# Kernel tuning notes

Hardware: AMD Instinct MI355X
Metric: run time of the kernel (lower is better)

Reference implementation:

```python
import math
import jax, jax.numpy as jnp
from jax import lax
import numpy as np

D_MODEL = 1024
BATCH = 2
SEQ = 8192
DEPTH = 1

SSD_EXPAND = 2
D_INNER = SSD_EXPAND * D_MODEL
SSD_HEAD_DIM = 64
SSD_HEADS = D_INNER // SSD_HEAD_DIM
SSD_GROUPS = 4
D_STATE = 128
CONV_WIDTH = 4
SSD_CHUNK = 128
D_XBC = D_INNER + 2 * SSD_GROUPS * D_STATE
DIFF_HEADS = 8
DIFF_HEAD_DIM = 64
DIFF_V_DIM = 2 * DIFF_HEAD_DIM
DIFF_QK = DIFF_HEADS * 2 * DIFF_HEAD_DIM
DIFF_V = DIFF_HEADS * DIFF_V_DIM
Q_BLOCK = 128
MEM_LEN = 256
MEM_HEADS = 4
MEM_HEAD_DIM = D_MODEL // MEM_HEADS
PEER_HEADS = 8
PEER_N_KEYS = 128
PEER_N_EXPERTS = PEER_N_KEYS * PEER_N_KEYS
PEER_D_KEY = 256
PEER_HALF = PEER_D_KEY // 2
PEER_TOPK = 16
PEER_BLOCK = 128
ALPHA = (2 * DEPTH) ** 0.25
BETA = (8 * DEPTH) ** -0.25
LN_EPS = 1e-5
RMS_EPS = 1e-5
D_IN_PROJ = D_INNER + D_XBC + SSD_HEADS + 2 * DIFF_QK + DIFF_V + 2 * D_MODEL


def _split_cols(h):
    sizes = (D_INNER, D_XBC, SSD_HEADS, DIFF_QK, DIFF_QK, DIFF_V, D_MODEL, D_MODEL)
    offs = np.cumsum(sizes)[:-1].tolist()
    return jnp.split(h, offs, axis=-1)


def layer_norm(x, g, b):
    xf = x.astype(jnp.float32)
    mu = jnp.mean(xf, axis=-1, keepdims=True)
    var = jnp.mean(jnp.square(xf - mu), axis=-1, keepdims=True)
    return ((xf - mu) * lax.rsqrt(var + LN_EPS) * g + b).astype(x.dtype)


def rms_norm(x, w):
    xf = x.astype(jnp.float32)
    xf = xf * lax.rsqrt(jnp.mean(jnp.square(xf), axis=-1, keepdims=True) + RMS_EPS)
    return (xf * w).astype(x.dtype)


def causal_dwconv(x, w, b):
    y = lax.conv_general_dilated(
        x, w[:, None, :], window_strides=(1,), padding=[(CONV_WIDTH - 1, 0)],
        dimension_numbers=("NWC", "WIO", "NWC"), feature_group_count=x.shape[-1])
    return y + b


def ssd_chunked(X, dtA, Bm, Cm):
    b, l, h, p = X.shape
    g, n = Bm.shape[2], Bm.shape[3]
    e = h // g
    c = l // SSD_CHUNK
    L = SSD_CHUNK
    X = X.reshape(b, c, L, g, e, p)
    A = dtA.astype(jnp.float32).reshape(b, c, L, g, e)
    Bm = Bm.reshape(b, c, L, g, n)
    Cm = Cm.reshape(b, c, L, g, n)
    Acs = jnp.cumsum(A, axis=2)
    AcsT = jnp.moveaxis(Acs, 2, -1)
    seg = AcsT[..., :, None] - AcsT[..., None, :]
    tril = jnp.tril(jnp.ones((L, L), dtype=bool))
    decay = jnp.exp(jnp.where(tril, seg, -jnp.inf))
    CB = jnp.einsum("bclgn,bcsgn->bcgls", Cm, Bm)
    M = CB[:, :, :, None] * decay
    y_diag = jnp.einsum("bcgels,bcsgep->bclgep", M, X)
    decay_states = jnp.exp(Acs[:, :, -1:] - Acs)
    states = jnp.einsum("bclgn,bclgep->bcgepn", Bm, X * decay_states[..., None])
    chunk_decay = jnp.exp(Acs[:, :, -1])

    def step(h_prev, inp):
        st, dec = inp
        return h_prev * dec[..., None, None] + st, h_prev

    h0 = jnp.zeros_like(states[:, 0])
    _, prev = lax.scan(step, h0, (jnp.moveaxis(states, 1, 0), jnp.moveaxis(chunk_decay, 1, 0)))
    prev = jnp.moveaxis(prev, 0, 1)
    y_off = jnp.einsum("bclgn,bcgepn->bclgep", Cm, prev) * jnp.exp(Acs)[..., None]
    return (y_diag + y_off).reshape(b, l, h, p)


def mamba2_branch(z, xbc, dt_raw, conv_w, conv_b, dt_bias, a_log, d_skip, norm_w):
    bsz, seq, _ = z.shape
    xbc = jax.nn.silu(causal_dwconv(xbc, conv_w, conv_b))
    xs, bm, cm = jnp.split(xbc, [D_INNER, D_INNER + SSD_GROUPS * D_STATE], axis=-1)
    dt = jax.nn.softplus(dt_raw.astype(jnp.float32) + dt_bias.astype(jnp.float32))
    a = -jnp.exp(a_log.astype(jnp.float32))
    xh = xs.reshape(bsz, seq, SSD_HEADS, SSD_HEAD_DIM)
    y = ssd_chunked(xh * dt[..., None], dt * a,
                    bm.reshape(bsz, seq, SSD_GROUPS, D_STATE),
                    cm.reshape(bsz, seq, SSD_GROUPS, D_STATE))
    y = y + d_skip[:, None] * xh
    y = y.reshape(bsz, seq, D_INNER) * jax.nn.silu(z)
    yg = y.astype(jnp.float32).reshape(bsz, seq, SSD_GROUPS, D_INNER // SSD_GROUPS)
    yg = yg * lax.rsqrt(jnp.mean(jnp.square(yg), axis=-1, keepdims=True) + RMS_EPS)
    return (yg.reshape(bsz, seq, D_INNER) * norm_w).astype(z.dtype)


def diff_attention(q, k, v, lam, lambda_init, subln_w):
    bsz, seq, _ = q.shape
    nb = seq // Q_BLOCK
    qb = q.reshape(bsz, nb, Q_BLOCK, DIFF_HEADS, 2, DIFF_HEAD_DIM).transpose(1, 0, 3, 4, 2, 5)
    qb = qb * (DIFF_HEAD_DIM ** -0.5)
    kt = k.reshape(bsz, seq, DIFF_HEADS, 2, DIFF_HEAD_DIM).transpose(0, 2, 3, 1, 4)
    vt = v.reshape(bsz, seq, DIFF_HEADS, DIFF_V_DIM).transpose(0, 2, 1, 3)
    key_pos = jnp.arange(seq)

    def one_block(args):
        qblk, blk = args
        s = jnp.einsum("bhmqd,bhmkd->bhmqk", qblk, kt).astype(jnp.float32)
        q_pos = blk * Q_BLOCK + jnp.arange(Q_BLOCK)
        s = jnp.where(key_pos[None, :] <= q_pos[:, None], s, -jnp.inf)
        p = jax.nn.softmax(s, axis=-1)
        att = p[:, :, 0] - lam * p[:, :, 1]
        return jnp.einsum("bhqk,bhkv->bhqv", att.astype(vt.dtype), vt)

    o = lax.map(one_block, (qb, jnp.arange(nb)))
    o = o.transpose(1, 0, 3, 2, 4).reshape(bsz, seq, DIFF_HEADS, DIFF_V_DIM)
    o = rms_norm(o, subln_w) * (1.0 - lambda_init)
    return o.reshape(bsz, seq, DIFF_V)


def memory_cross_attention(x, mem, wq, wk, wv, wo):
    bsz, seq, _ = x.shape
    m = mem.shape[1]
    q = (x @ wq).reshape(bsz, seq, MEM_HEADS, MEM_HEAD_DIM)
    k = (mem @ wk).reshape(bsz, m, MEM_HEADS, MEM_HEAD_DIM)
    v = (mem @ wv).reshape(bsz, m, MEM_HEADS, MEM_HEAD_DIM)
    s = jnp.einsum("bshd,bmhd->bhsm", q, k).astype(jnp.float32) * (MEM_HEAD_DIM ** -0.5)
    p = jax.nn.softmax(s, axis=-1).astype(x.dtype)
    o = jnp.einsum("bhsm,bmhd->bshd", p, v).reshape(bsz, seq, D_MODEL)
    return o @ wo


def peer_ffn(x, wq, sub_keys, peer_u, peer_v):
    bsz, seq, _ = x.shape
    q = (x @ wq).reshape(bsz, seq, PEER_HEADS, 2, PEER_HALF)
    s = jnp.einsum("bshtd,htkd->bshtk", q, sub_keys).astype(jnp.float32)
    top_s, top_i = lax.top_k(s, PEER_TOPK)
    cand_s = (top_s[..., 0, :, None] + top_s[..., 1, None, :]).reshape(bsz, seq, PEER_HEADS, PEER_TOPK * PEER_TOPK)
    cand_i = (top_i[..., 0, :, None] * PEER_N_KEYS + top_i[..., 1, None, :]).reshape(bsz, seq, PEER_HEADS, PEER_TOPK * PEER_TOPK)
    best_s, best_j = lax.top_k(cand_s, PEER_TOPK)
    idx = jnp.take_along_axis(cand_i, best_j, axis=-1)
    gate = jax.nn.softmax(best_s, axis=-1).astype(x.dtype)
    nb = seq // PEER_BLOCK

    def blockify(t):
        return t.reshape(bsz, nb, PEER_BLOCK, *t.shape[2:]).swapaxes(0, 1)

    def one_block(args):
        xb, ib, gb = args
        u = jnp.take(peer_u, ib, axis=0)
        hid = jnp.einsum("bqhkd,bqd->bqhk", u, xb)
        w = gb * jax.nn.gelu(hid, approximate=False)
        vv = jnp.take(peer_v, ib, axis=0)
        return jnp.einsum("bqhk,bqhkd->bqd", w, vv)

    y = lax.map(one_block, (blockify(x), blockify(idx), blockify(gate)))
    return y.swapaxes(0, 1).reshape(bsz, seq, D_MODEL)


def setup_inputs(seed: int = 0) -> dict:
    key = jax.random.key(seed)
    ks = iter(jax.random.split(key, 40))

    def nrm(shape, std):
        return jax.random.normal(next(ks), shape, jnp.float32) * std

    def near_one(shape):
        return 1.0 + 0.01 * jax.random.normal(next(ks), shape, jnp.float32)

    dt0 = jnp.exp(jax.random.uniform(next(ks), (DEPTH, SSD_HEADS), jnp.float32,
                                     math.log(1e-3), math.log(1e-1)))
    dt_bias = dt0 + jnp.log(-jnp.expm1(-dt0))
    a_log = jnp.log(jax.random.uniform(next(ks), (DEPTH, SSD_HEADS), jnp.float32, 1.0, 16.0))
    return {
        "x": nrm((BATCH, SEQ, D_MODEL), 1.0),
        "mem": nrm((BATCH, MEM_LEN, D_MODEL), 1.0),
        "w_in": nrm((DEPTH, D_MODEL, D_IN_PROJ), D_MODEL ** -0.5),
        "conv_w": nrm((DEPTH, CONV_WIDTH, D_XBC), CONV_WIDTH ** -0.5),
        "conv_b": nrm((DEPTH, D_XBC), 0.01),
        "dt_bias": dt_bias,
        "a_log": a_log,
        "d_skip": near_one((DEPTH, SSD_HEADS)),
        "ssd_norm_w": near_one((DEPTH, D_INNER)),
        "w_ssd_br": nrm((DEPTH, D_INNER, D_MODEL), D_INNER ** -0.5),
        "lam_q": nrm((DEPTH, 2, DIFF_HEAD_DIM), 0.1),
        "lam_k": nrm((DEPTH, 2, DIFF_HEAD_DIM), 0.1),
        "subln_w": near_one((DEPTH, DIFF_V_DIM)),
        "w_diff_br": nrm((DEPTH, DIFF_V, D_MODEL), DIFF_V ** -0.5),
        "gate_bias": nrm((DEPTH, 2, D_MODEL), 0.01),
        "w_o": nrm((DEPTH, D_MODEL, D_MODEL), BETA * D_MODEL ** -0.5),
        "ln1_g": near_one((DEPTH, D_MODEL)),
        "ln1_b": nrm((DEPTH, D_MODEL), 0.01),
        "w_cq": nrm((DEPTH, D_MODEL, D_MODEL), D_MODEL ** -0.5),
        "w_ck": nrm((DEPTH, D_MODEL, D_MODEL), D_MODEL ** -0.5),
        "w_cv": nrm((DEPTH, D_MODEL, D_MODEL), D_MODEL ** -0.5),
        "w_co": nrm((DEPTH, D_MODEL, D_MODEL), BETA * D_MODEL ** -0.5),
        "ln2_g": near_one((DEPTH, D_MODEL)),
        "ln2_b": nrm((DEPTH, D_MODEL), 0.01),
        "w_pq": nrm((DEPTH, D_MODEL, PEER_HEADS * PEER_D_KEY), D_MODEL ** -0.5),
        "sub_keys": nrm((DEPTH, PEER_HEADS, 2, PEER_N_KEYS, PEER_HALF), PEER_HALF ** -0.5),
        "peer_u": nrm((DEPTH, PEER_N_EXPERTS, D_MODEL), D_MODEL ** -0.5),
        "peer_v": nrm((DEPTH, PEER_N_EXPERTS, D_MODEL), BETA * PEER_HEADS ** -0.5),
        "ln3_g": near_one((DEPTH, D_MODEL)),
# ... rest of the reference not shown
```

## Files before the change

kernel.hip:

```cpp
#include <hip/hip_runtime.h>
#include <hip/hip_cooperative_groups.h>
namespace cg = cooperative_groups;
#include <cstdio>
#include <cstdint>
#include <cmath>
#include <type_traits>

typedef unsigned short bf16_t;
typedef float f32x4 __attribute__((ext_vector_type(4)));
typedef unsigned u32x4 __attribute__((ext_vector_type(4)));
typedef unsigned u32x2 __attribute__((ext_vector_type(2)));

constexpr int D = 1024, BATCH = 2, SEQ = 8192, M = BATCH * SEQ;
constexpr int DI = 2048, NH = 32, HP = 64, NG = 4, DS = 128, DXBC = 3072;
constexpr int AH = 8, AD = 64, AV = 128;
constexpr int MEML = 256, MH = 4, MHD = 256;
constexpr int PH = 8, PK = 128, PDK = 256, PHALF = 128, PTOP = 16;
constexpr int NIN = 10272, NINP = 10240;
constexpr float ALPHA = 1.189207115002721f;
constexpr float LOG2E = 1.4426950408889634f;
constexpr float QSCALE = 0.125f * LOG2E;
constexpr float CQSCALE = 0.0625f * LOG2E;
constexpr float LAMBDA_INIT = 0.2f;
constexpr int HC_Z = 0, HC_XBC = 2048, HC_Q = 5120, HC_K = 6144, HC_V = 7168, HC_GS = 8192, HC_GA = 9216, HP_ = NINP;

constexpr size_t MiB = 1u << 20;
constexpr size_t WS_CTL = 0;
constexpr size_t WS_WIN = 1 * MiB;
constexpr size_t WS_WSSD = 21 * MiB;
constexpr size_t WS_WDIFF = 25 * MiB, WS_WO = 27 * MiB, WS_WCQ = 29 * MiB, WS_WCKV = 31 * MiB  , WS_WCO = 35 * MiB;
constexpr size_t WS_WPQ = 37 * MiB;
constexpr size_t WS_SUBK = 41 * MiB;
constexpr size_t WS_MEMB = 42 * MiB;
constexpr size_t WS_KCVC = 43 * MiB;
constexpr size_t WS_DT = 45 * MiB;
constexpr size_t WS_XB = 47 * MiB;
constexpr size_t WS_H = 79 * MiB;
constexpr size_t WS_T1 = 239 * MiB;
constexpr size_t WS_PU = 47 * MiB, WS_PV = 63 * MiB;
constexpr size_t WS_X1B = 79 * MiB;
constexpr size_t WS_QC = 143 * MiB, WS_XO = 175 * MiB;
constexpr size_t WS_QP = 207 * MiB;
constexpr size_t WS_IDX = 143 * MiB, WS_GATE = 151 * MiB;
constexpr size_t WS_END = 271 * MiB;
constexpr int CW_LAM = 64;

__device__ __forceinline__ int opaque_tid() { int t = threadIdx.x; asm volatile("" : "+v"(t)); return t; }
__device__ __forceinline__ unsigned f2bf(float f) { unsigned u = __builtin_bit_cast(unsigned, f); return (u + 0x7fffu + ((u >> 16) & 1u)) >> 16; }
__device__ __forceinline__ float bf2f(unsigned h) { return __builtin_bit_cast(float, h << 16); }
__device__ __forceinline__ unsigned pk2(float lo, float hi) { return f2bf(lo) | (f2bf(hi) << 16); }
__device__ __forceinline__ float bflo(unsigned w) { return __builtin_bit_cast(float, w << 16); }
__device__ __forceinline__ float bfhi(unsigned w) { return __builtin_bit_cast(float, w & 0xffff0000u); }
__device__ __forceinline__ float sigmoidf_(float v) { return __builtin_amdgcn_rcpf(1.f + __expf(-v)); }
__device__ __forceinline__ float siluf_(float v) { return v * __builtin_amdgcn_rcpf(1.f + __expf(-v)); }
__device__ __forceinline__ float wave_sum(float v) {
#pragma unroll
    for (int o = 1; o < 64; o <<= 1) v += __shfl_xor(v, o);
    return v;
}
__device__ __forceinline__ float wave_max(float v) {
#pragma unroll
    for (int o = 1; o < 64; o <<= 1) v = fmaxf(v, __shfl_xor(v, o));
    return v;
}

__device__ __forceinline__ void store_bf16x8(bf16_t* p, const float (&v)[8]) { u32x4 w; w.x = pk2(v[0], v[1]); w.y = pk2(v[2], v[3]); w.z = pk2(v[4], v[5]); w.w = pk2(v[6], v[7]); *(u32x4*)p = w; }
struct EpiPlain { bf16_t* O; int ldc; float scale;
    __device__ __forceinline__ void operator()(int row, int col0, const float (&v)[8]) const { float o[8];
#pragma unroll
        for (int j = 0; j < 8; ++j) o[j] = v[j] * scale; store_bf16x8(O + (size_t)row * ldc + col0, o); } };
struct EpiInProj { bf16_t* H; const float* gate_bias;
    __device__ __forceinline__ void operator()(int row, int col0, const float (&v)[8]) const { float o[8];
        if (col0 >= HC_GS) { const float* gb = gate_bias + (col0 - HC_GS);
#pragma unroll
            for (int j = 0; j < 8; ++j) o[j] = sigmoidf_(v[j] + gb[j]); }
        else { const float s = (col0 >= HC_Q && col0 < HC_K) ? QSCALE : 1.f;
#pragma unroll
            for (int j = 0; j < 8; ++j) o[j] = v[j] * s; }
        store_bf16x8(H + (size_t)row * HP_ + col0, o); } };
struct EpiGate1 { const bf16_t* H; float* T1;
    __device__ __forceinline__ void operator()(int row, int col0, const float (&v)[8]) const {
        const u32x4 g = *(const u32x4*)(H + (size_t)row * HP_ + HC_GS + col0); const unsigned gw[4] = {g.x, g.y, g.z, g.w};
        float* t = T1 + (size_t)row * D + col0;
#pragma unroll
        for (int j = 0; j < 4; ++j) { t[2 * j] = bflo(gw[j]) * v[2 * j]; t[2 * j + 1] = bfhi(gw[j]) * v[2 * j + 1]; } } };
struct EpiGate2 { bf16_t* H; const float* T1;
    __device__ __forceinline__ void operator()(int row, int col0, const float (&v)[8]) const {
        const u32x4 g = *(const u32x4*)(H + (size_t)row * HP_ + HC_GA + col0); const unsigned gw[4] = {g.x, g.y, g.z, g.w};
        const float* t = T1 + (size_t)row * D + col0; float o[8];
#pragma unroll
        for (int j = 0; j < 4; ++j) { o[2 * j] = t[2 * j] + bflo(gw[j]) * v[2 * j]; o[2 * j + 1] = t[2 * j + 1] + bfhi(gw[j]) * v[2 * j + 1]; }
        store_bf16x8(H + (size_t)row * HP_ + HC_K + col0, o); } };
struct EpiResid { const float* base; float* out; int row_off; int pad_;
    __device__ __forceinline__ void operator()(int row, int col0, const float (&v)[8]) const {
        const size_t o = (size_t)(row + row_off) * D + col0;
#pragma unroll
// ... 566 lines not shown
            for (int s2 = 0; s2 < 2; ++s2) { u32x4 a; a.x = cvtpk(acc[mt][8 * s2], acc[mt][8 * s2 + 1]); a.y = cvtpk(acc[mt][8 * s2 + 2], acc[mt][8 * s2 + 3]); a.z = cvtpk(acc[mt][8 * s2 + 4], acc[mt][8 * s2 + 5]); a.w = cvtpk(acc[mt][8 * s2 + 6], acc[mt][8 * s2 + 7]);
                pf[mt][s2] = __builtin_bit_cast(bf16x8, a); }
    }
    __syncthreads();
    stage(lds, VcT + ((size_t)b * D + h * 256) * MEML, MEML, tid);
    __syncthreads();
    const XA_LAS unsigned char* vb = lds + c32 * RP + 8 * hh;
    bf16_t* op = XO + (size_t)tok * D + h * 256 + 4 * hh;
#pragma unroll 1
    for (int dt = 0; dt < 8; ++dt) {
        f32x16 acc = (f32x16){0.f, 0.f, 0.f, 0.f, 0.f, 0.f, 0.f, 0.f, 0.f, 0.f, 0.f, 0.f, 0.f, 0.f, 0.f, 0.f};
#pragma unroll
        for (int mt = 0; mt < 8; ++mt)
#pragma unroll
            for (int s2 = 0; s2 < 2; ++s2) {
                const s16x4 lo = *(const XA_LAS s16x4*)(vb + (32 * dt) * RP + (32 * mt + 16 * s2) * 2), hi = *(const XA_LAS s16x4*)(vb + (32 * dt) * RP + (32 * mt + 16 * s2 + 8) * 2);
                const bf16x8 vf = (bf16x8){lo[0], lo[1], lo[2], lo[3], hi[0], hi[1], hi[2], hi[3]};
                acc = __builtin_amdgcn_mfma_f32_32x32x16_bf16(vf, pf[mt][s2], acc, 0, 0, 0);
            }
#pragma unroll
        for (int q = 0; q < 4; ++q) { u32x2 o; o.x = cvtpk(acc[4 * q] * inv, acc[4 * q + 1] * inv); o.y = cvtpk(acc[4 * q + 2] * inv, acc[4 * q + 3] * inv); *(u32x2*)(op + 32 * dt + 8 * q) = o; }
    }
    __syncthreads();
}
}

namespace sp {
#define SP_LAS __attribute__((address_space(3)))
#define SP_LDSWAIT() do { asm volatile("s_waitcnt lgkmcnt(0)" ::: "memory"); } while (0)
__device__ __forceinline__ void transpose_item(const float* __restrict__ W, int ldw, int col0, int K, int nblk, bf16_t* __restrict__ WT, int row_off, SP_LAS float* scr, int item, int lane) {
    const int kb = item / nblk, nb = item % nblk, k0 = 64 * kb, n0 = 32 * nb;
#pragma unroll 8
    for (int i = 0; i < 32; ++i) { const int kk = 2 * i + (lane >> 5); scr[kk * 33 + (lane & 31)] = W[(size_t)(k0 + kk) * ldw + col0 + n0 + (lane & 31)]; }
    SP_LDSWAIT();
    const int cc = lane & 7;
#pragma unroll
    for (int j = 0; j < 4; ++j) { const int n = (lane >> 3) + 8 * j; const SP_LAS float* s = scr + (8 * cc) * 33 + n;
        u32x4 o; o.x = pk2(s[0 * 33], s[1 * 33]); o.y = pk2(s[2 * 33], s[3 * 33]); o.z = pk2(s[4 * 33], s[5 * 33]); o.w = pk2(s[6 * 33], s[7 * 33]);
        *(u32x4*)(WT + (size_t)(row_off + n0 + n) * K + k0 + 8 * cc) = o; }
    SP_LDSWAIT();
}
__device__ __forceinline__ void cvt_range(const float* __restrict__ src, bf16_t* __restrict__ dst, size_t n4, size_t gtid, size_t gthreads) {
    for (size_t i = gtid; i < n4; i += gthreads) { const f32x4 v = ((const f32x4*)src)[i]; u32x2 o; o.x = pk2(v.x, v.y); o.y = pk2(v.z, v.w); ((u32x2*)dst)[i] = o; }
}

__device__ __forceinline__ void cvt_fp8_range(const float* __restrict__ src, unsigned char* __restrict__ dst, size_t n16, float scale, size_t gtid, size_t gthreads) {
    for (size_t i = gtid; i < n16; i += gthreads) {
        const f32x4* sp4 = (const f32x4*)src + 4 * i; u32x4 o; unsigned ow[4];
#pragma unroll
        for (int q = 0; q < 4; ++q) { const f32x4 v = sp4[q];
            const float a = fminf(fmaxf(v.x * scale, -448.f), 448.f), b = fminf(fmaxf(v.y * scale, -448.f), 448.f), c2 = fminf(fmaxf(v.z * scale, -448.f), 448.f), d2 = fminf(fmaxf(v.w * scale, -448.f), 448.f);
            int p = 0; p = __builtin_amdgcn_cvt_pk_fp8_f32(a, b, p, false); p = __builtin_amdgcn_cvt_pk_fp8_f32(c2, d2, p, true); ow[q] = (unsigned)p; }
        o.x = ow[0]; o.y = ow[1]; o.z = ow[2]; o.w = ow[3];
        ((u32x4*)dst)[i] = o;
    }
}
__device__ __forceinline__ void dt_stage_w(SP_LAS float* Wl, const float* __restrict__ w_in) {
    const int tid = opaque_tid();
#pragma unroll 8
    for (int i = 0; i < 64; ++i) { const int idx = tid + 512 * i; Wl[idx] = w_in[(size_t)(idx >> 5) * NIN + 5120 + (idx & 31)]; }
}
__device__ __forceinline__ void dt_item(SP_LAS float* Wl, SP_LAS float* xs, SP_LAS float* part, const float* __restrict__ x, const float* __restrict__ dt_bias, float* __restrict__ DT, int item) {
    const int tid = opaque_tid(), lane = tid & 63, w = tid >> 6, m0 = item * 4;
#pragma unroll
    for (int i = 0; i < 2; ++i) { const int q = tid + 512 * i; *(SP_LAS f32x4*)(xs + 4 * q) = ((const f32x4*)(x + (size_t)m0 * D))[q]; }
    __syncthreads();
    const int h = lane & 31, r = w >> 1, kq = (w & 1) * 2 + (lane >> 5);
    const SP_LAS float* xp = xs + r * 1024 + kq * 256; const SP_LAS float* wp = Wl + (kq * 256) * 32 + h;
    float a0 = 0.f, a1 = 0.f;
#pragma unroll 8
    for (int k = 0; k < 256; k += 2) { a0 = fmaf(xp[k], wp[k * 32], a0); a1 = fmaf(xp[k + 1], wp[(k + 1) * 32], a1); }
    float acc = a0 + a1;
    acc += __shfl_xor(acc, 32);
    if ((w & 1) && lane < 32) part[r * 32 + h] = acc;
    __syncthreads();
    if (!(w & 1) && lane < 32) { const float v = acc + part[r * 32 + h] + dt_bias[h]; DT[(size_t)(m0 + r) * 32 + h] = v > 20.f ? v : log1pf(expf(v)); }
}
__device__ __forceinline__ void ln_row(float* __restrict__ X, const float* __restrict__ g, const float* __restrict__ b, bf16_t* __restrict__ XB, int row, int lane) {
    f32x4* xr = (f32x4*)(X + (size_t)row * D) + lane;
    f32x4 v[4]; float s = 0.f;
#pragma unroll
    for (int j = 0; j < 4; ++j) { v[j] = xr[64 * j]; s += (v[j].x + v[j].y) + (v[j].z + v[j].w); }
    const float mean = wave_sum(s) * (1.f / D); float s2 = 0.f;
#pragma unroll
    for (int j = 0; j < 4; ++j) { v[j] = v[j] - mean; s2 += (v[j].x * v[j].x + v[j].y * v[j].y) + (v[j].z * v[j].z + v[j].w * v[j].w); }
    const float rstd = rsqrtf(wave_sum(s2) * (1.f / D) + 1e-5f);
#pragma unroll
    for (int j = 0; j < 4; ++j) { const int c = 4 * lane + 256 * j; const f32x4 gg = *(const f32x4*)(g + c), bb = *(const f32x4*)(b + c);
        f32x4 o = v[j] * rstd * gg + bb; xr[64 * j] = o;
        u32x2 pb; pb.x = pk2(o.x, o.y); pb.y = pk2(o.z, o.w); *(u32x2*)(XB + (size_t)row * D + c) = pb; }
}
__device__ __forceinline__ void xattn_pair(SP_LAS float* L, const bf16_t* __restrict__ QC, const bf16_t* __restrict__ KCVC, bf16_t* __restrict__ XO, int tok0) {
    const int t512 = opaque_tid(); const int half = t512 >> 8, tid = t512 & 255, lane = tid & 63, wv = tid >> 6, tok = tok0 + half, b = tok / SEQ;
    SP_LAS float* qs = L + half * 1024; SP_LAS float* ps = L + 2048 + half * 256; SP_LAS float* red = L + 2560 + half * 8;
    for (int i = tid; i < 1024; i += 256) qs[i] = bf2f(QC[(size_t)tok * D + i]);
    __syncthreads();
    const bf16_t* KV = KCVC + (size_t)b * MEML * 2048;
    for (int h = 0; h < MH; ++h) {
        const bf16_t* kp = KV + (size_t)tid * 2048 + h * 256;
        float s = 0.f;
        for (int d = 0; d < 256; d += 8) { const u32x4 w = *(const u32x4*)(kp + d); const SP_LAS float* q = qs + h * 256 + d;
            s += q[0] * bflo(w.x) + q[1] * bfhi(w.x) + q[2] * bflo(w.y) + q[3] * bfhi(w.y) + q[4] * bflo(w.z) + q[5] * bfhi(w.z) + q[6] * bflo(w.w) + q[7] * bfhi(w.w); }
        float mx = wave_max(s); if (lane == 0) red[wv] = mx; __syncthreads();
        mx = fmaxf(fmaxf(red[0], red[1]), fmaxf(red[2], red[3]));
        const float p = exp2f(s - mx);
        float sm = wave_sum(p); if (lane == 0) red[4 + wv] = sm; ps[tid] = p; __syncthreads();
        sm = (red[4] + red[5]) + (red[6] + red[7]);
// ... 159 lines not shown
__device__ __forceinline__ unsigned xb_add(unsigned* p, unsigned v) { return __hip_atomic_fetch_add(p, v, __ATOMIC_RELAXED, __HIP_MEMORY_SCOPE_AGENT); }
__device__ __forceinline__ unsigned xb_xcc_id() { return (unsigned)__builtin_amdgcn_s_getreg((3 << 11) | 20) & 0xFu; }
#define XB_SPIN(cond, bar) do { unsigned _sp = 0; while (cond) { __builtin_amdgcn_s_sleep(1); \
    if ((++_sp & 255u) == 0u) { if (xb_ld(&(bar)[XB_TMO])) break; if (_sp > XB_SPIN_CAP) { atomicAdd(&(bar)[XB_TMO], 1u); break; } } } } while (0)
struct XcdBarrier { unsigned* bar; unsigned x; volatile LAS unsigned* st; };
__device__ __forceinline__ XcdBarrier xcd_barrier_post(unsigned* bar, volatile LAS unsigned* st) {
    XcdBarrier b; b.bar = bar; b.x = xb_xcc_id(); b.st = st;
    if (threadIdx.x == 0) (void)xb_add(&bar[XB_XCNT(b.x)], 1u);
    return b;
}
__device__ __forceinline__ void xcd_barrier_complete(unsigned* bar, unsigned x, unsigned& nloc, unsigned& nx) {
    const unsigned G = gridDim.x * gridDim.y * gridDim.z;
    unsigned sum, cnt, mine, sp = 0u;
    for (;;) {
        sum = 0u; cnt = 0u; mine = 0u;
#pragma unroll
        for (unsigned j = 0; j < 16; ++j) { const unsigned c = xb_ld(&bar[XB_XCNT(j)]); sum += c; cnt += (c > 0u) ? 1u : 0u; mine = (j == x) ? c : mine; }
        if (sum == G) break;
        __builtin_amdgcn_s_sleep(1);
        if ((++sp & 255u) == 0u) { if (xb_ld(&bar[XB_TMO])) break; if (sp > XB_SPIN_CAP) { atomicAdd(&bar[XB_TMO], 1u); break; } }
    }
    nloc = mine > 0u ? mine : 1u; nx = cnt > 0u ? cnt : 1u;
}
__device__ __forceinline__ void xcd_barrier(const XcdBarrier& b) {
    asm volatile("s_waitcnt vmcnt(0)" ::: "memory");
    __syncthreads();
    if (threadIdx.x == 0) {
        unsigned* bar = b.bar;
        __builtin_amdgcn_s_waitcnt(0);
        unsigned nloc = b.st[0], nx = b.st[1];
        if (nloc == 0u) { xcd_barrier_complete(bar, b.x, nloc, nx); b.st[0] = nloc; b.st[1] = nx; }
        const unsigned old = xb_add(&bar[XB_XSUB(b.x)], 1u);
        const unsigned gen = old / nloc;
        if (old + 1u == (gen + 1u) * nloc) {
            __builtin_amdgcn_fence(__ATOMIC_RELEASE, "agent");
            asm volatile("s_waitcnt vmcnt(0)" ::: "memory");
            const unsigned og = xb_add(&bar[XB_TOP], 1u);
            const unsigned tg = og / nx;
            if (og + 1u == (tg + 1u) * nx) xb_add(&bar[XB_TOPGEN], 1u);
            else XB_SPIN(xb_ld(&bar[XB_TOPGEN]) == tg, bar);
            __builtin_amdgcn_fence(__ATOMIC_ACQUIRE, "agent");
            xb_add(&bar[XB_XGEN(b.x)], 1u);
            asm volatile("s_waitcnt vmcnt(0)" ::: "memory");
        } else {
            XB_SPIN(xb_ld(&bar[XB_XGEN(b.x)]) == gen, bar);
            __builtin_amdgcn_fence(__ATOMIC_ACQUIRE, "agent");
            asm volatile("s_waitcnt vmcnt(0)" ::: "memory");
        }
    }
    __syncthreads();
}
constexpr int CW_BAR = 4096;
constexpr int MISC_OFF = 147456;

struct Params { const float* in[30]; float* out; unsigned char* ws; };
template <class F> __device__ __forceinline__ void run_gemm(unsigned char* lds, const bf16_t* A, int lda, const bf16_t* Bt, int Mr, int N, int K, F f) {
    pg8::Gemm g{A, Bt, Mr, N, K, lda}; pg8::StaticOrder S; S.init(Mr, N, gridDim.x, blockIdx.x); pg8::EpiAdapt<F> E{f};
    pg8::gemm_phase<pg8::EpiAdapt<F>, pg8::StaticOrder, true>((PG8_LAS unsigned char*)lds, g, S, E);
}
#ifndef PROBE_ATTN
#define PROBE_ATTN 0
#endif
#ifndef PROBE_SSD
#define PROBE_SSD 0
#endif
#ifndef PROBE_SYNC
#define PROBE_SYNC 0
#endif
#define KA_LAS __attribute__((address_space(4)))
#define PH_BEGIN const KA_LAS unsigned char* ka_ = (const KA_LAS unsigned char*)__builtin_amdgcn_kernarg_segment_ptr(); asm volatile("" : "+s"(ka_))
#define PIN(k) (*(const float* const KA_LAS*)(ka_ + 8 * (k)))
#define POUT (*(float* const KA_LAS*)(ka_ + 240))
#define PWS (*(unsigned char* const KA_LAS*)(ka_ + 248))
__global__ void __launch_bounds__(512, 2) hybrid_fwd(Params P) {
    extern __shared__ __attribute__((aligned(16))) unsigned char lds[];
    cg::grid_group grid = cg::this_grid();
    { PH_BEGIN; volatile LAS unsigned* misc = (volatile LAS unsigned*)((LAS unsigned char*)lds + MISC_OFF);
      if (threadIdx.x < 16) misc[threadIdx.x] = 0u;
      __syncthreads();
      (void)xcd_barrier_post((unsigned*)(PWS + WS_CTL) + CW_BAR, misc);
      if (PWS == nullptr) grid.sync(); }
#define GSYNC() do { PH_BEGIN; XcdBarrier xb_; xb_.bar = (unsigned*)(PWS + WS_CTL) + CW_BAR; xb_.x = xb_xcc_id(); xb_.st = (volatile LAS unsigned*)((LAS unsigned char*)lds + MISC_OFF); xcd_barrier(xb_); } while (0)
    {
        PH_BEGIN; unsigned char* ws = PWS;
        const int tid = opaque_tid(), lane = tid & 63, wave = __builtin_amdgcn_readfirstlane(tid >> 6), c = blockIdx.x, G = gridDim.x;
        const size_t gtid = (size_t)c * 512 + tid, gthreads = (size_t)G * 512; const int gw = c * 8 + wave, NGW = G * 8;
        const float* w_in = PIN(2);
        bf16_t* WinT = (bf16_t*)(ws + WS_WIN); bf16_t* WckvT = (bf16_t*)(ws + WS_WCKV);
        SP_LAS float* scr = (SP_LAS float*)lds + wave * (64 * 33);
        constexpr int I0 = 2560, I1 = 5120, I2 = 6144, I3 = 6656, I4 = 7168, I5 = 7680, I6 = 8192, I7 = 8704, I8 = 9216, I9 = 10240;
        for (int it = gw; it < I9; it += NGW) {
            if (it < I0) sp::transpose_item(w_in, NIN, 0, D, 160, WinT, 0, scr, it, lane);
            else if (it < I1) sp::transpose_item(w_in, NIN, 5152, D, 160, WinT, 5120, scr, it - I0, lane);
            else if (it < I2) sp::transpose_item(PIN(9), D, 0, DI, 32, (bf16_t*)(ws + WS_WSSD), 0, scr, it - I1, lane);
            else if (it < I3) sp::transpose_item(PIN(13), D, 0, D, 32, (bf16_t*)(ws + WS_WDIFF), 0, scr, it - I2, lane);
            else if (it < I4) sp::transpose_item(PIN(15), D, 0, D, 32, (bf16_t*)(ws + WS_WO), 0, scr, it - I3, lane);
            else if (it < I5) sp::transpose_item(PIN(18), D, 0, D, 32, (bf16_t*)(ws + WS_WCQ), 0, scr, it - I4, lane);
            else if (it < I6) sp::transpose_item(PIN(19), D, 0, D, 32, WckvT, 0, scr, it - I5, lane);
            else if (it < I7) sp::transpose_item(PIN(20), D, 0, D, 32, WckvT, 1024, scr, it - I6, lane);
            else if (it < I8) sp::transpose_item(PIN(21), D, 0, D, 32, (bf16_t*)(ws + WS_WCO), 0, scr, it - I7, lane);
            else sp::transpose_item(PIN(24), 2048, 0, D, 64, (bf16_t*)(ws + WS_WPQ), 0, scr, it - I8, lane);
        }
        const float* x = PIN(0);
        sp::cvt_range(x, (bf16_t*)(ws + WS_XB), (size_t)M * D / 4, gtid, gthreads);
        sp::cvt_range(PIN(1), (bf16_t*)(ws + WS_MEMB), (size_t)BATCH * MEML * D / 4, gtid, gthreads);
        sp::cvt_range(PIN(25), (bf16_t*)(ws + WS_SUBK), (size_t)PH * 2 * PK * PHALF / 4, gtid, gthreads);
// ... 29 lines not shown
        GSYNC();
        { PH_BEGIN; unsigned char* ws = PWS; const int tid = opaque_tid();
          for (size_t i = (size_t)blockIdx.x * 512 + tid; i < 131072; i += (size_t)gridDim.x * 512) ssd::scan_phase((bf16_t*)(ws + WS_T1), (const float*)(ws + WS_CTL) + 1024, (int)i); }
        GSYNC();
        { PH_BEGIN; unsigned char* ws = PWS; const int c = blockIdx.x, G = gridDim.x;
#if PROBE_SSD
          for (int u = c; u < 256; u += G) ssd::phaseA_unit((SS_LAS unsigned char*)lds, (bf16_t*)(ws + WS_H), (const float*)(ws + WS_DT) + (size_t)b * SEQ * 32, PIN(3), PIN(4), PIN(6), (bf16_t*)(POUT + (size_t)SEQ * D), (float*)(ws + WS_CTL) + 8192, u >> 2, u & 3);
          for (int u = c; u < 256; u += G) ssd::phaseC_unit<false>((SS_LAS unsigned char*)lds, (bf16_t*)(ws + WS_H), (const float*)(ws + WS_DT) + (size_t)b * SEQ * 32, PIN(3), PIN(4), PIN(6), PIN(7), PIN(8), (const bf16_t*)(ws + WS_T1), u >> 2, u & 3);
#endif
          for (int u = c; u < 256; u += G) ssd::phaseC_unit((SS_LAS unsigned char*)lds, (bf16_t*)(ws + WS_H), (const float*)(ws + WS_DT) + (size_t)b * SEQ * 32, PIN(3), PIN(4), PIN(6), PIN(7), PIN(8), (const bf16_t*)(ws + WS_T1), u >> 2, u & 3); }
        GSYNC();
        { PH_BEGIN; unsigned char* ws = PWS; bf16_t* H = (bf16_t*)(ws + WS_H); float* T1 = (float*)(ws + WS_T1);
          run_gemm(lds, H + HC_Z, HP_, (const bf16_t*)(ws + WS_WSSD), SEQ, D, DI, EpiGate1{H, T1});
          run_gemm(lds, H + HC_Q, HP_, (const bf16_t*)(ws + WS_WDIFF), SEQ, D, D, EpiGate2{H, T1});
          if (b == BATCH - 1 && 2 * (int)blockIdx.x >= (int)gridDim.x) { const int tid = opaque_tid(); const int half = (gridDim.x + 1) / 2;
              const size_t gt = (size_t)(blockIdx.x - half) * 512 + tid, gn = (size_t)(gridDim.x - half) * 512;
              sp::cvt_fp8_range(PIN(26), ws + WS_PU, (size_t)PK * PK * D / 16, sp::PEER_SU, gt, gn);
              sp::cvt_fp8_range(PIN(27), ws + WS_PV, (size_t)PK * PK * D / 16, sp::PEER_SV, gt, gn); } }
        GSYNC();
        { PH_BEGIN; unsigned char* ws = PWS;
          run_gemm(lds, (const bf16_t*)(ws + WS_H) + HC_K, HP_, (const bf16_t*)(ws + WS_WO), SEQ, D, D, EpiResid{PIN(0), POUT, b * SEQ, 0}); }
        GSYNC();
        if (b + 1 < BATCH) {
            { PH_BEGIN; unsigned char* ws = PWS;
              run_gemm(lds, (const bf16_t*)(ws + WS_XB) + (size_t)(b + 1) * SEQ * D, D, (const bf16_t*)(ws + WS_WIN), SEQ, NINP, D, EpiInProj{(bf16_t*)(ws + WS_H), PIN(14)}); }
            GSYNC();
        }
    }
    { PH_BEGIN; unsigned char* ws = PWS; const int tid = opaque_tid(), lane = tid & 63, wave = __builtin_amdgcn_readfirstlane(tid >> 6), c = blockIdx.x, G = gridDim.x;
      float* out = POUT; const float* g = PIN(16); const float* bb = PIN(17); bf16_t* XB = (bf16_t*)(ws + WS_X1B);
      for (int r = c * 8 + wave; r < M; r += G * 8) sp::ln_row(out, g, bb, XB, r, lane); }
    GSYNC();
    { PH_BEGIN; unsigned char* ws = PWS;
      run_gemm(lds, (const bf16_t*)(ws + WS_X1B), D, (const bf16_t*)(ws + WS_WCQ), M, D, D, EpiPlain{(bf16_t*)(ws + WS_QC), D, CQSCALE}); }
    GSYNC();
    { PH_BEGIN; unsigned char* ws = PWS; const int c = blockIdx.x, G = gridDim.x;
      for (int u = c; u < 256; u += G) xattn::unit((XA_LAS unsigned char*)lds, (const bf16_t*)(ws + WS_QC), (const bf16_t*)(ws + WS_KCVC), (const bf16_t*)(ws + WS_KCVC) + (size_t)BATCH * MEML * D, (bf16_t*)(ws + WS_XO), u >> 2, u & 3); }
    GSYNC();
    { PH_BEGIN; unsigned char* ws = PWS; float* out = POUT;
      run_gemm(lds, (const bf16_t*)(ws + WS_XO), D, (const bf16_t*)(ws + WS_WCO), M, D, D, EpiResid{out, out, 0, 0}); }
    GSYNC();
    { PH_BEGIN; unsigned char* ws = PWS; const int tid = opaque_tid(), lane = tid & 63, wave = __builtin_amdgcn_readfirstlane(tid >> 6), c = blockIdx.x, G = gridDim.x;
      float* out = POUT; const float* g = PIN(22); const float* bb = PIN(23); bf16_t* XB = (bf16_t*)(ws + WS_X1B);
      for (int r = c * 8 + wave; r < M; r += G * 8) sp::ln_row(out, g, bb, XB, r, lane); }
    GSYNC();
    { PH_BEGIN; unsigned char* ws = PWS;
      run_gemm(lds, (const bf16_t*)(ws + WS_X1B), D, (const bf16_t*)(ws + WS_WPQ), M, 2048, D, EpiPlain{(bf16_t*)(ws + WS_QP), 2048, 1.f}); }
    GSYNC();
    { PH_BEGIN; unsigned char* ws = PWS; const int c = blockIdx.x, G = gridDim.x;
      for (int t = 64 * c; t < M; t += 64 * G)
          for (int hp = 0; hp < 4; ++hp) psel::step((PS_LAS int*)lds, (const bf16_t*)(ws + WS_QP), (const bf16_t*)(ws + WS_SUBK), (int*)(ws + WS_IDX), (float*)(ws + WS_GATE), t, hp); }
    GSYNC();
    { PH_BEGIN; unsigned char* ws = PWS; const int tid = opaque_tid(), lane = tid & 63, wave = __builtin_amdgcn_readfirstlane(tid >> 6);
      float* out = POUT; const float* g3 = PIN(28); const float* b3 = PIN(29);
      for (int t = blockIdx.x * 8 + wave; t < M; t += gridDim.x * 8) sp::gather_wave(out, out, ws + WS_PU, ws + WS_PV, (const int*)(ws + WS_IDX), (const float*)(ws + WS_GATE), g3, b3, t, lane); }
}

extern "C" void kernel_launch(void* const* d_in, const int* in_sizes, int n_in, void* d_out, int out_size, void* d_ws, size_t ws_size, hipStream_t stream) {
    static int grid_blocks = 0;
    if (grid_blocks == 0) {
        if (n_in != 30 || out_size != M * D || ws_size < WS_END) { fprintf(stderr, "kernel_launch: unexpected sizes n_in %d out %d ws %zu (need %zu)\n", n_in, out_size, ws_size, (size_t)WS_END); grid_blocks = -1; return; }
        int dev = 0, cus = 0, per_cu = 0;
        (void)hipGetDevice(&dev); (void)hipDeviceGetAttribute(&cus, hipDeviceAttributeMultiprocessorCount, dev);
        (void)hipFuncSetAttribute((const void*)hybrid_fwd, hipFuncAttributeMaxDynamicSharedMemorySize, LDS_BYTES);
        if (hipOccupancyMaxActiveBlocksPerMultiprocessor(&per_cu, (const void*)hybrid_fwd, 512, LDS_BYTES) != hipSuccess || per_cu < 1) { fprintf(stderr, "kernel_launch: occupancy query failed (%d)\n", per_cu); per_cu = 1; }
        (void)hipGetLastError();
        grid_blocks = cus * 1;
    }
    if (grid_blocks < 0) return;
    if (hipMemsetAsync(d_ws, 0, 65536, stream) != hipSuccess) { fprintf(stderr, "kernel_launch: memset of control words failed\n"); return; }
    Params p{};
    for (int i = 0; i < 30; ++i) p.in[i] = (const float*)d_in[i];
    p.out = (float*)d_out; p.ws = (unsigned char*)d_ws;
    void* args[] = {&p};
    hipError_t e = hipLaunchCooperativeKernel((const void*)hybrid_fwd, dim3(grid_blocks), dim3(512), args, LDS_BYTES, stream);
    if (e != hipSuccess) fprintf(stderr, "cooperative launch failed: %s (grid %d)\n", hipGetErrorString(e), grid_blocks);
}
```

Measured before the change: 2.587 ms.

## Split PEER expert gather into per-slice U and V phases with XCC-local ownership

Reorders the fp8 PEER expert tables so each 128-column slice of all experts is contiguous, then replaces the fused per-token gather with three grid phases: a U phase writing per-slice partial dot products, a V phase that sums the partials, applies gate and GELU, and accumulates the weighted V rows into the residual, and a separate LayerNorm pass. Blocks on the same XCC are assigned the same column slice, so each XCC's L2 only holds one eighth of the expert tables. Partial sums are software-pipelined with double-buffered gathers. This adds two grid syncs and a partial-sum buffer round trip through memory.

```diff
diff --git a/kernel.hip b/kernel.hip
--- a/kernel.hip
+++ b/kernel.hip
@@ -42,6 +42,7 @@
 constexpr size_t WS_QC = 143 * MiB, WS_XO = 175 * MiB;
 constexpr size_t WS_QP = 207 * MiB;
 constexpr size_t WS_IDX = 143 * MiB, WS_GATE = 151 * MiB;
+constexpr size_t WS_PART = 207 * MiB;
 constexpr size_t WS_END = 271 * MiB;
 constexpr int CW_LAM = 64;
 
@@ -714,7 +715,7 @@
             const float a = fminf(fmaxf(v.x * scale, -448.f), 448.f), b = fminf(fmaxf(v.y * scale, -448.f), 448.f), c2 = fminf(fmaxf(v.z * scale, -448.f), 448.f), d2 = fminf(fmaxf(v.w * scale, -448.f), 448.f);
             int p = 0; p = __builtin_amdgcn_cvt_pk_fp8_f32(a, b, p, false); p = __builtin_amdgcn_cvt_pk_fp8_f32(c2, d2, p, true); ow[q] = (unsigned)p; }
         o.x = ow[0]; o.y = ow[1]; o.z = ow[2]; o.w = ow[3];
-        ((u32x4*)dst)[i] = o;
+        const size_t e_ = i >> 6, cg_ = i & 63; ((u32x4*)dst)[(cg_ >> 3) * ((size_t)PK * PK * 8) + e_ * 8 + (cg_ & 7)] = o;
     }
 }
 __device__ __forceinline__ void dt_stage_w(SP_LAS float* Wl, const float* __restrict__ w_in) {
@@ -980,6 +981,122 @@
 }
 constexpr int CW_BAR = 4096;
 constexpr int MISC_OFF = 147456;
+
+
+namespace peer2 {
+#define P2_LAS __attribute__((address_space(3)))
+typedef float f32x2v __attribute__((ext_vector_type(2)));
+constexpr int CW_TICK = 8192;
+__device__ __forceinline__ float dpp_add_xor1(float v) { return v + __builtin_bit_cast(float, __builtin_amdgcn_update_dpp(0, __builtin_bit_cast(int, v), 0xB1, 0xf, 0xf, true)); }
+__device__ __forceinline__ float dpp_add_xor2(float v) { return v + __builtin_bit_cast(float, __builtin_amdgcn_update_dpp(0, __builtin_bit_cast(int, v), 0x4E, 0xf, 0xf, true)); }
+__device__ __forceinline__ float dpp_add_hmir(float v) { return v + __builtin_bit_cast(float, __builtin_amdgcn_update_dpp(0, __builtin_bit_cast(int, v), 0x141, 0xf, 0xf, true)); }
+__device__ __forceinline__ float dpp_ror8(float v) { return __builtin_bit_cast(float, __builtin_amdgcn_update_dpp(0, __builtin_bit_cast(int, v), 0x128, 0xf, 0xf, true)); }
+__device__ __forceinline__ float swap32_sum(float a, float b) { auto r = __builtin_amdgcn_permlane32_swap(__builtin_bit_cast(unsigned, a), __builtin_bit_cast(unsigned, b), false, false); return __builtin_bit_cast(float, r[0]) + __builtin_bit_cast(float, r[1]); }
+struct Own { int j, rank, nrank, nsl; };
+__device__ __forceinline__ Own ownership(unsigned* ctl, P2_LAS unsigned* scr, int phase, int wave) {
+    const int G = gridDim.x;
+    if (threadIdx.x == 0) {
+        unsigned* bar = ctl + CW_BAR; bool uni = (G % 8) == 0;
+        for (int j = 0; j < 8; ++j) uni = uni && (xb_ld(&bar[XB_XCNT(j)]) == (unsigned)(G / 8));
+        const unsigned xcc = xb_xcc_id();
+        if (uni && xcc < 8u) { scr[0] = xcc; scr[1] = xb_add(&ctl[CW_TICK + 64 * (8 * phase + (int)xcc)], 1u); }
+        else { scr[0] = blockIdx.x & 7; scr[1] = blockIdx.x >> 3; }
+    }
+    __syncthreads();
+    Own o;
+    if (G % 8 == 0) { o.j = (int)scr[0]; o.rank = (int)scr[1] * 8 + wave; o.nrank = G; o.nsl = 8; }
+    else { o.j = 0; o.rank = blockIdx.x * 8 + wave; o.nrank = G * 8; o.nsl = 1; }
+    return o;
+}
+__device__ __forceinline__ float dot16_fp8(const float (&x)[16], const u32x4 u) {
+    const unsigned w[4] = {u.x, u.y, u.z, u.w}; f32x2v a = {0.f, 0.f};
+#pragma unroll
+    for (int q = 0; q < 4; ++q) { const f32x2v lo = __builtin_amdgcn_cvt_pk_f32_fp8((int)w[q], false), hi = __builtin_amdgcn_cvt_pk_f32_fp8((int)w[q], true);
+        a = __builtin_elementwise_fma((f32x2v){x[4 * q], x[4 * q + 1]}, lo, a); a = __builtin_elementwise_fma((f32x2v){x[4 * q + 2], x[4 * q + 3]}, hi, a); }
+    return a.x + a.y;
+}
+__device__ __forceinline__ void u_wave(const float* __restrict__ X, const unsigned char* __restrict__ PU, const int* __restrict__ IDX, float* __restrict__ PART, int j, int rank, int nrank, int lane) {
+    const int sub = lane & 7, grp = lane >> 3, col0 = 128 * j + 16 * sub;
+    float* part = PART + (size_t)j * M * 128 + 16 * grp;
+#define PU_LOADIDX(idv, xv, t_) do { const int tt_ = ((t_) < M) ? (t_) : (M - 1); const u32x4* ip_ = (const u32x4*)(IDX + (size_t)tt_ * 128 + 16 * grp); \
+        _Pragma("unroll") for (int q_ = 0; q_ < 4; ++q_) { const u32x4 v_ = ip_[q_]; idv[4 * q_] = (int)v_.x; idv[4 * q_ + 1] = (int)v_.y; idv[4 * q_ + 2] = (int)v_.z; idv[4 * q_ + 3] = (int)v_.w; } \
+        const f32x4* xp_ = (const f32x4*)(X + (size_t)tt_ * D + col0); \
+        _Pragma("unroll") for (int q_ = 0; q_ < 4; ++q_) { const f32x4 v_ = xp_[q_]; xv[4 * q_] = v_.x; xv[4 * q_ + 1] = v_.y; xv[4 * q_ + 2] = v_.z; xv[4 * q_ + 3] = v_.w; } } while (0)
+#define PU_GATHER(ubv, idv) do { _Pragma("unroll") for (int it_ = 0; it_ < 16; ++it_) ubv[it_] = *(const u32x4*)(PU + (size_t)j * (PK * PK * 128) + (size_t)idv[it_] * 128 + 16 * sub); } while (0)
+#define PU_COMPUTE(ubv, xv, t_) do { float k0_ = 0.f, k1_ = 0.f; _Pragma("unroll") for (int it_ = 0; it_ < 16; ++it_) { float a_ = dot16_fp8(xv, ubv[it_]); a_ = dpp_add_xor1(a_); a_ = dpp_add_xor2(a_); a_ = dpp_add_hmir(a_); \
+            if (it_ < 8) k0_ = ((it_ & 7) == sub) ? a_ : k0_; else k1_ = ((it_ & 7) == sub) ? a_ : k1_; } \
+        if ((t_) < M) { part[(size_t)(t_) * 128 + sub] = k0_; part[(size_t)(t_) * 128 + sub + 8] = k1_; } } while (0)
+    int idA[16], idB[16]; float xA[16], xB[16], xc[16]; u32x4 ubA[16], ubB[16];
+    int t = rank;
+    PU_LOADIDX(idA, xA, t); PU_GATHER(ubA, idA);
+    PU_LOADIDX(idB, xB, t + nrank);
+    for (; t < M; t += 2 * nrank) {
+        PU_GATHER(ubB, idB);
+#pragma unroll
+        for (int q = 0; q < 16; ++q) xc[q] = xA[q];
+        PU_LOADIDX(idA, xA, t + 2 * nrank);
+        PU_COMPUTE(ubA, xc, t);
+        PU_GATHER(ubA, idA);
+#pragma unroll
+        for (int q = 0; q < 16; ++q) xc[q] = xB[q];
+        PU_LOADIDX(idB, xB, t + 3 * nrank);
+        PU_COMPUTE(ubB, xc, t + nrank);
+    }
+#undef PU_LOADIDX
+#undef PU_GATHER
+#undef PU_COMPUTE
+}
+__device__ __forceinline__ void v_wave(float* __restrict__ X, const unsigned char* __restrict__ PV, const int* __restrict__ IDX, const float* __restrict__ GATE, const float* __restrict__ PART, P2_LAS float* wbuf, int j, int rank, int nrank, int lane) {
+    const int sub = lane & 7, grp = lane >> 3, col0 = 128 * j + 16 * sub;
+    const bool h32 = (lane & 32) != 0, h16 = (lane & 16) != 0, h8 = (lane & 8) != 0; const int cq = ((lane >> 5) & 1) * 8 + ((lane >> 4) & 1) * 4 + ((lane >> 3) & 1) * 2;
+#define PV_ISSUE(vbv, hv, gv, t_) do { const int tt_ = ((t_) < M) ? (t_) : (M - 1); int id_[16]; const u32x4* ip_ = (const u32x4*)(IDX + (size_t)tt_ * 128 + 16 * grp); \
+        _Pragma("unroll") for (int q_ = 0; q_ < 4; ++q_) { const u32x4 v_ = ip_[q_]; id_[4 * q_] = (int)v_.x; id_[4 * q_ + 1] = (int)v_.y; id_[4 * q_ + 2] = (int)v_.z; id_[4 * q_ + 3] = (int)v_.w; } \
+        _Pragma("unroll") for (int it_ = 0; it_ < 16; ++it_) vbv[it_] = *(const u32x4*)(PV + (size_t)j * (PK * PK * 128) + (size_t)id_[it_] * 128 + 16 * sub); \
+        _Pragma("unroll") for (int jj_ = 0; jj_ < 8; ++jj_) { const float* pp_ = PART + ((size_t)jj_ * M + tt_) * 128; hv[2 * jj_] = pp_[lane]; hv[2 * jj_ + 1] = pp_[64 + lane]; } \
+        gv[0] = GATE[(size_t)tt_ * 128 + lane]; gv[1] = GATE[(size_t)tt_ * 128 + 64 + lane]; } while (0)
+#define PV_COMPUTE(vbv, hv, gv, t_) do { float h0_ = 0.f, h1_ = 0.f; _Pragma("unroll") for (int jj_ = 0; jj_ < 8; ++jj_) { h0_ += hv[2 * jj_]; h1_ += hv[2 * jj_ + 1]; } \
+        h0_ *= (1.f / sp::PEER_SU); h1_ *= (1.f / sp::PEER_SU); \
+        const float w0_ = gv[0] * 0.5f * h0_ * (1.f + erff(h0_ * 0.70710678118654752f)), w1_ = gv[1] * 0.5f * h1_ * (1.f + erff(h1_ * 0.70710678118654752f)); \
+        f32x2v y_[8]; _Pragma("unroll") for (int q_ = 0; q_ < 8; ++q_) y_[q_] = (f32x2v){0.f, 0.f}; \
+        wbuf[lane] = w0_; wbuf[64 + lane] = w1_; asm volatile("s_waitcnt lgkmcnt(0)" ::: "memory");        \
+        float wl_[16]; _Pragma("unroll") for (int q_ = 0; q_ < 4; ++q_) { const f32x4 v_ = *(const P2_LAS f32x4*)(wbuf + 16 * grp + 4 * q_); wl_[4 * q_] = v_.x; wl_[4 * q_ + 1] = v_.y; wl_[4 * q_ + 2] = v_.z; wl_[4 * q_ + 3] = v_.w; } \
+        asm volatile("s_waitcnt lgkmcnt(0)" ::: "memory"); \
+        _Pragma("unroll") for (int it_ = 0; it_ < 16; ++it_) { const float wq_ = wl_[it_]; \
+            const unsigned ww_[4] = {vbv[it_].x, vbv[it_].y, vbv[it_].z, vbv[it_].w}; const f32x2v wv_ = {wq_, wq_}; \
+            _Pragma("unroll") for (int q_ = 0; q_ < 4; ++q_) { y_[2 * q_] = __builtin_elementwise_fma(wv_, __builtin_amdgcn_cvt_pk_f32_fp8((int)ww_[q_], false), y_[2 * q_]); y_[2 * q_ + 1] = __builtin_elementwise_fma(wv_, __builtin_amdgcn_cvt_pk_f32_fp8((int)ww_[q_], true), y_[2 * q_ + 1]); } } \
+        float yy_[16]; _Pragma("unroll") for (int k_ = 0; k_ < 8; ++k_) { yy_[2 * k_] = y_[k_].x; yy_[2 * k_ + 1] = y_[k_].y; } \
+          \
+        float y8_[8], y4_[4], y2_[2]; \
+        _Pragma("unroll") for (int k_ = 0; k_ < 8; ++k_) y8_[k_] = (h32 ? yy_[k_ + 8] : yy_[k_]) + __shfl_xor(h32 ? yy_[k_] : yy_[k_ + 8], 32); \
+        _Pragma("unroll") for (int k_ = 0; k_ < 4; ++k_) y4_[k_] = (h16 ? y8_[k_ + 4] : y8_[k_]) + __shfl_xor(h16 ? y8_[k_] : y8_[k_ + 4], 16); \
+        _Pragma("unroll") for (int k_ = 0; k_ < 2; ++k_) y2_[k_] = (h8 ? y4_[k_ + 2] : y4_[k_]) + dpp_ror8(h8 ? y4_[k_] : y4_[k_ + 2]); \
+        if ((t_) < M) { f32x2v* xp_ = (f32x2v*)(X + (size_t)(t_) * D + col0 + cq); f32x2v xv_ = *xp_; \
+            xv_.x = ALPHA * xv_.x + y2_[0] * (1.f / sp::PEER_SV); xv_.y = ALPHA * xv_.y + y2_[1] * (1.f / sp::PEER_SV); *xp_ = xv_; } } while (0)
+    u32x4 vbA[16], vbB[16]; float hA[16], hB[16], gA[2], gB[2];
+    int t = rank;
+    PV_ISSUE(vbA, hA, gA, t);
+    for (; t < M; t += 2 * nrank) {
+        PV_ISSUE(vbB, hB, gB, t + nrank);
+        PV_COMPUTE(vbA, hA, gA, t);
+        PV_ISSUE(vbA, hA, gA, t + 2 * nrank);
+        PV_COMPUTE(vbB, hB, gB, t + nrank);
+    }
+#undef PV_ISSUE
+#undef PV_COMPUTE
+}
+__device__ __forceinline__ void ln_row_plain(float* __restrict__ X, const float* __restrict__ g, const float* __restrict__ b, int row, int lane) {
+    f32x4* xr = (f32x4*)(X + (size_t)row * D) + lane;
+    f32x4 v[4]; float s = 0.f;
+#pragma unroll
+    for (int jq = 0; jq < 4; ++jq) { v[jq] = xr[64 * jq]; s += (v[jq].x + v[jq].y) + (v[jq].z + v[jq].w); }
+    const float mean = wave_sum(s) * (1.f / D); float s2 = 0.f;
+#pragma unroll
+    for (int jq = 0; jq < 4; ++jq) { v[jq] = v[jq] - mean; s2 += (v[jq].x * v[jq].x + v[jq].y * v[jq].y) + (v[jq].z * v[jq].z + v[jq].w * v[jq].w); }
+    const float rstd = rsqrtf(wave_sum(s2) * (1.f / D) + 1e-5f);
+#pragma unroll
+    for (int jq = 0; jq < 4; ++jq) { const int c = 4 * lane + 256 * jq; const f32x4 gg = *(const f32x4*)(g + c), bb = *(const f32x4*)(b + c); xr[64 * jq] = v[jq] * rstd * gg + bb; }
+}
+}
 
 struct Params { const float* in[30]; float* out; unsigned char* ws; };
 template <class F> __device__ __forceinline__ void run_gemm(unsigned char* lds, const bf16_t* A, int lda, const bf16_t* Bt, int Mr, int N, int K, F f) {
@@ -1115,8 +1232,16 @@
           for (int hp = 0; hp < 4; ++hp) psel::step((PS_LAS int*)lds, (const bf16_t*)(ws + WS_QP), (const bf16_t*)(ws + WS_SUBK), (int*)(ws + WS_IDX), (float*)(ws + WS_GATE), t, hp); }
     GSYNC();
     { PH_BEGIN; unsigned char* ws = PWS; const int tid = opaque_tid(), lane = tid & 63, wave = __builtin_amdgcn_readfirstlane(tid >> 6);
+      const peer2::Own o = peer2::ownership((unsigned*)(ws + WS_CTL), (P2_LAS unsigned*)lds, 0, wave);
+      for (int jj = o.j; jj < 8; jj += o.nsl) peer2::u_wave(POUT, ws + WS_PU, (const int*)(ws + WS_IDX), (float*)(ws + WS_PART), jj, o.rank, o.nrank, lane); }
+    GSYNC();
+    { PH_BEGIN; unsigned char* ws = PWS; const int tid = opaque_tid(), lane = tid & 63, wave = __builtin_amdgcn_readfirstlane(tid >> 6);
+      const peer2::Own o = peer2::ownership((unsigned*)(ws + WS_CTL), (P2_LAS unsigned*)lds, 1, wave);
+      for (int jj = o.j; jj < 8; jj += o.nsl) peer2::v_wave(POUT, ws + WS_PV, (const int*)(ws + WS_IDX), (const float*)(ws + WS_GATE), (const float*)(ws + WS_PART), (P2_LAS float*)lds + 64 + wave * 128, jj, o.rank, o.nrank, lane); }
+    GSYNC();
+    { PH_BEGIN; const int tid = opaque_tid(), lane = tid & 63, wave = __builtin_amdgcn_readfirstlane(tid >> 6);
       float* out = POUT; const float* g3 = PIN(28); const float* b3 = PIN(29);
-      for (int t = blockIdx.x * 8 + wave; t < M; t += gridDim.x * 8) sp::gather_wave(out, out, ws + WS_PU, ws + WS_PV, (const int*)(ws + WS_IDX), (const float*)(ws + WS_GATE), g3, b3, t, lane); }
+      for (int r = blockIdx.x * 8 + wave; r < M; r += gridDim.x * 8) peer2::ln_row_plain(out, g3, b3, r, lane); }
 }
 
 extern "C" void kernel_launch(void* const* d_in, const int* in_sizes, int n_in, void* d_out, int out_size, void* d_ws, size_t ws_size, hipStream_t stream) {
```

New measurement: 2.479 ms. 4.2% less time.
